# Performance work log

Hardware: AMD Instinct MI355X
Metric: run time of the kernel (lower is better)

The kernel has to match this reference:

```python
"""Hybrid bidirectional encoder trunk (DEPTH layers, Griffin-style parallel gated branches).

Per layer, with h = RMSNorm(x):
  [hy_in | qkv(3 dilation groups) | gate_logits] = h @ W_in          (one combined projection)
  y_hy  = x0 * BiLongConv(x1 * v)      Hyena order 2, centred width-3 short conv, implicit filters
  y_att = LSE-weighted mix over dilation groups of dilated sliding-window attention (rotary)
  x = x + ( sigmoid(g_hy) * (y_hy @ P_hy) + sigmoid(g_att) * (y_att @ P_att) ) @ W_o
  x = x + relu(RMSNorm(x) @ W1)^2 @ W2
followed by one final RMSNorm.
Input  x: (BATCH, SEQ, D_MODEL) float32.  Output: (BATCH, SEQ, D_MODEL).
"""
import math
import jax
import jax.numpy as jnp
from jax import lax

D_MODEL = 1024
BATCH = 16
SEQ = 2048
DEPTH = 2

HEAD_DIM = 64
ATTN_HEADS = 8
DILATED_GROUPS = ((128, 1), (512, 4), (2048, 16))
N_GROUPS = len(DILATED_GROUPS)
ATTN_WIDTH = ATTN_HEADS * HEAD_DIM
ROPE_THETA = 10000.0
NEG_INF = -1e30
HYENA_WIDTH = D_MODEL // 2
SHORT_CONV = 3
FILTER_BANDS = 16
FILTER_EMB_DIM = 1 + 2 * FILTER_BANDS
FILTER_HIDDEN = 64
FILTER_INNER = 2
DECAY_TARGET = 1e-2
FAST_DECAY_PCT = 0.3
SLOW_DECAY_PCT = 1.5
N_BRANCHES = 2
HY_IN_WIDTH = 3 * HYENA_WIDTH
QKV_WIDTH = N_GROUPS * 3 * ATTN_WIDTH
IN_WIDTH = HY_IN_WIDTH + QKV_WIDTH + N_BRANCHES * D_MODEL
D_FF = 4 * D_MODEL
RMS_EPS = 1e-6


def rmsnorm(x, gain):
    xf = x.astype(jnp.float32)
    y = xf * lax.rsqrt(jnp.mean(jnp.square(xf), axis=-1, keepdims=True) + RMS_EPS)
    return (y * gain.astype(jnp.float32)).astype(x.dtype)


def rotary(t, positions):
    half = t.shape[-1] // 2
    inv_freq = ROPE_THETA ** (-jnp.arange(half, dtype=jnp.float32) / half)
    ang = positions.astype(jnp.float32)[:, None] * inv_freq[None, :]
    cos = jnp.cos(ang)[None, :, None, :]
    sin = jnp.sin(ang)[None, :, None, :]
    tf = t.astype(jnp.float32)
    t1, t2 = tf[..., :half], tf[..., half:]
    return jnp.concatenate([t1 * cos - t2 * sin, t2 * cos + t1 * sin], axis=-1).astype(t.dtype)


def short_conv_centred(u, w, b):
    k_width = w.shape[0]
    s = u.shape[1]
    pad = k_width // 2
    up = jnp.pad(u, ((0, 0), (pad, k_width - 1 - pad), (0, 0)))
    out = b
    for tap in range(k_width):
        out = out + up[:, tap:tap + s] * w[tap]
    return out


def hyena_filters(length, w1, b1, w_inner, b_inner, w_out, freq):
    f32 = lambda a: a.astype(jnp.float32)
    n = jnp.arange(length, dtype=jnp.float32)
    t = n / max(length - 1, 1)
    bands = jnp.linspace(1e-4, FILTER_BANDS - 1, FILTER_BANDS, dtype=jnp.float32)
    ang = (2.0 * math.pi / length) * n[:, None] * bands[None, :]
    z = jnp.concatenate([t[:, None], jnp.cos(ang), -jnp.sin(ang)], axis=-1)
    fr = f32(freq)
    hid = jnp.sin(fr * (z @ f32(w1) + f32(b1)))
    for i in range(FILTER_INNER):
        hid = jnp.sin(fr * (hid @ f32(w_inner[i]) + f32(b_inner[i])))
    filt = (hid @ f32(w_out)).reshape(length, 2, HYENA_WIDTH)
    max_decay = math.log(DECAY_TARGET) / FAST_DECAY_PCT
    min_decay = math.log(DECAY_TARGET) / SLOW_DECAY_PCT
    deltas = jnp.abs(jnp.linspace(min_decay, max_decay, HYENA_WIDTH, dtype=jnp.float32))
    window = jnp.exp(-t[:, None] * deltas[None, :])
    filt = filt * window[:, None, :]
    return filt[:, 0], filt[:, 1]


def bidir_fftconv(u, h_fwd, h_bwd, d_skip):
    length, chans = u.shape[1], u.shape[2]
    n_fft = 2 * length
    kern = jnp.concatenate([h_fwd, jnp.zeros((1, chans), jnp.float32), h_bwd[:0:-1]], axis=0)
    uf = u.astype(jnp.float32)
    u_f = jnp.fft.rfft(uf, n=n_fft, axis=1)
    k_f = jnp.fft.rfft(kern, n=n_fft, axis=0)
    y = jnp.fft.irfft(u_f * k_f[None], n=n_fft, axis=1)[:, :length]
    return (y + uf * d_skip.astype(jnp.float32)).astype(u.dtype)


def dilated_window_attention(q, k, v, dilation, radius):
    b, s, h, e = q.shape
    n = s // dilation
    blk = radius
    nb = -(-n // blk)
    n_pad = nb * blk

    def to_sub(t):
        return t.reshape(b, n, dilation, h, e).transpose(0, 2, 1, 3, 4)

    def band(t):
        tp = jnp.pad(t, ((0, 0), (0, 0), (blk, n_pad - n + blk), (0, 0), (0, 0)))
        tp = tp.reshape(b, dilation, nb + 2, blk, h, e)
        return jnp.concatenate([tp[:, :, :-2], tp[:, :, 1:-1], tp[:, :, 2:]], axis=3)

    qs = jnp.pad(to_sub(q) * (HEAD_DIM ** -0.5), ((0, 0), (0, 0), (0, n_pad - n), (0, 0), (0, 0)))
    qb = qs.reshape(b, dilation, nb, blk, h, e)
    kb = band(to_sub(k))
    vb = band(to_sub(v))
    q_idx = jnp.arange(nb)[:, None] * blk + jnp.arange(blk)[None, :]
    k_idx = (jnp.arange(nb)[:, None] - 1) * blk + jnp.arange(3 * blk)[None, :]
    rel = k_idx[:, None, :] - q_idx[:, :, None]
    valid = (jnp.abs(rel) <= radius) & (k_idx[:, None, :] >= 0) & (k_idx[:, None, :] < n)
    scores = jnp.einsum('bdnqhe,bdnkhe->bdnhqk', qb, kb).astype(jnp.float32)
    scores = jnp.where(valid[None, None, :, None], scores, NEG_INF)
    lse = jax.nn.logsumexp(scores, axis=-1)
    probs = jnp.exp(scores - lse[..., None]).astype(v.dtype)
    out = jnp.einsum('bdnhqk,bdnkhe->bdnqhe', probs, vb)
    out = out.reshape(b, dilation, n_pad, h, e)[:, :, :n].transpose(0, 2, 1, 3, 4).reshape(b, s, h, e)
    lse = lse.transpose(0, 1, 2, 4, 3).reshape(b, dilation, n_pad, h)[:, :, :n]
    lse = lse.transpose(0, 2, 1, 3).reshape(b, s, h)
    return out, lse


def hybrid_mixer(hn, w_in, conv_w, conv_b, filt_w1, filt_b1, filt_w_inner, filt_b_inner,
                 filt_w_out, filt_freq, hy_skip, p_hy, p_att, w_o):
    b, s, _ = hn.shape
    proj = hn @ w_in
    hy_in = proj[..., :HY_IN_WIDTH]
    qkv = proj[..., HY_IN_WIDTH:HY_IN_WIDTH + QKV_WIDTH]
    gate_logits = proj[..., HY_IN_WIDTH + QKV_WIDTH:]

    u = short_conv_centred(hy_in, conv_w, conv_b)
    x0, x1, hv = jnp.split(u, 3, axis=-1)
    h_fwd, h_bwd = hyena_filters(s, filt_w1, filt_b1, filt_w_inner, filt_b_inner, filt_w_out, filt_freq)
    y_hy = x0 * bidir_fftconv(x1 * hv, h_fwd, h_bwd, hy_skip)

    qkv = qkv.reshape(b, s, N_GROUPS, 3, ATTN_HEADS, HEAD_DIM)
    positions = jnp.arange(s)
    outs, lses = [], []
    for g, (window, dilation) in enumerate(DILATED_GROUPS):
        q = rotary(qkv[:, :, g, 0], positions)
        k = rotary(qkv[:, :, g, 1], positions)
        o_g, lse_g = dilated_window_attention(q, k, qkv[:, :, g, 2], dilation, window // (2 * dilation))
        outs.append(o_g)
        lses.append(lse_g)
    group_w = jax.nn.softmax(jnp.stack(lses, axis=0), axis=0).astype(hn.dtype)
    y_att = jnp.einsum('gbsh,gbshe->bshe', group_w, jnp.stack(outs, axis=0)).reshape(b, s, ATTN_WIDTH)

    gates = jax.nn.sigmoid(gate_logits)
    g_hy, g_att = gates[..., :D_MODEL], gates[..., D_MODEL:]
    merged = g_hy * (y_hy @ p_hy) + g_att * (y_att @ p_att)
    return merged @ w_o


def setup_inputs(seed: int = 0) -> dict:
    key = jax.random.key(seed)
    ks = jax.random.split(key, 20)

    def normal(k, shape, scale):
        return jax.random.normal(k, shape, jnp.float32) * scale

    return {
        "x": normal(ks[0], (BATCH, SEQ, D_MODEL), 1.0),
        "norm_mix": 1.0 + normal(ks[1], (DEPTH, D_MODEL), 0.02),
        "w_in": normal(ks[2], (DEPTH, D_MODEL, IN_WIDTH), D_MODEL ** -0.5),
        "conv_w": normal(ks[3], (DEPTH, SHORT_CONV, HY_IN_WIDTH), SHORT_CONV ** -0.5),
        "conv_b": normal(ks[4], (DEPTH, HY_IN_WIDTH), 0.02),
        "filt_w1": normal(ks[5], (DEPTH, FILTER_EMB_DIM, FILTER_HIDDEN), FILTER_EMB_DIM ** -0.5),
        "filt_b1": normal(ks[6], (DEPTH, FILTER_HIDDEN), 0.02),
        "filt_w_inner": normal(ks[7], (DEPTH, FILTER_INNER, FILTER_HIDDEN, FILTER_HIDDEN), FILTER_HIDDEN ** -0.5),
        "filt_b_inner": normal(ks[8], (DEPTH, FILTER_INNER, FILTER_HIDDEN), 0.02),
        "filt_w_out": normal(ks[9], (DEPTH, FILTER_HIDDEN, 2 * HYENA_WIDTH), 0.1 * FILTER_HIDDEN ** -0.5),
        "filt_freq": 1.0 + normal(ks[10], (DEPTH, FILTER_HIDDEN), 0.02),
        "hy_skip": normal(ks[11], (DEPTH, HYENA_WIDTH), 0.5),
        "p_hy": normal(ks[12], (DEPTH, HYENA_WIDTH, D_MODEL), HYENA_WIDTH ** -0.5),
        "p_att": normal(ks[13], (DEPTH, ATTN_WIDTH, D_MODEL), ATTN_WIDTH ** -0.5),
        "w_o": normal(ks[14], (DEPTH, D_MODEL, D_MODEL), D_MODEL ** -0.5),
        "norm_ffn": 1.0 + normal(ks[15], (DEPTH, D_MODEL), 0.02),
        "w_ff1": normal(ks[16], (DEPTH, D_MODEL, D_FF), D_MODEL ** -0.5),
        "w_ff2": normal(ks[17], (DEPTH, D_FF, D_MODEL), D_FF ** -0.5),
        "norm_final": 1.0 + normal(ks[18], (D_MODEL,), 0.02),
    }


def reference(x, norm_mix, w_in, conv_w, conv_b, filt_w1, filt_b1, filt_w_inner, filt_b_inner,
              filt_w_out, filt_freq, hy_skip, p_hy, p_att, w_o, norm_ffn, w_ff1, w_ff2, norm_final):
    for layer in range(DEPTH):
        hn = rmsnorm(x, norm_mix[layer])
        x = x + hybrid_mixer(hn, w_in[layer], conv_w[layer], conv_b[layer], filt_w1[layer], filt_b1[layer],
                             filt_w_inner[layer], filt_b_inner[layer], filt_w_out[layer], filt_freq[layer],
                             hy_skip[layer], p_hy[layer], p_att[layer], w_o[layer])
        hn = rmsnorm(x, norm_ffn[layer])
        x = x + jnp.square(jax.nn.relu(hn @ w_ff1[layer])) @ w_ff2[layer]
    return rmsnorm(x, norm_final)
```

## Files before the change

kernel.hip:

```cpp
#include <hip/hip_runtime.h>
#include <hip/hip_cooperative_groups.h>
#include <cstdio>
#include <cstdint>
namespace cg = cooperative_groups;

namespace pg8 {
#define PG8_LAS __attribute__((address_space(3)))
typedef unsigned short bf16_t;
typedef short bf16x8 __attribute__((ext_vector_type(8)));
typedef float f32x4 __attribute__((ext_vector_type(4)));
typedef unsigned u32x4 __attribute__((ext_vector_type(4)));
constexpr int BM = 256, BK = 64, HALF = 128, HTB = HALF * BK * 2  , STAGE_BYTES = 8 * HTB, NXCD = 8, WGM = 8;

__host__ __device__ __forceinline__ int lds_byte(int r, int c) { const int st = (r >> 4) * 2 + (c >> 5), rr = r & 15, cc = c & 31, ob = rr * 64 + cc * 2; return st * 1024 + (ob ^ (((ob >> 9) & 1) << 5)); }
__host__ __device__ __forceinline__ void stage_rc(int b, int& R, int& C) { const int st = b / 1024, sb = b % 1024, swz = sb ^ (((sb >> 9) & 1) << 5); R = (st >> 1) * 16 + swz / 64; C = (st & 1) * 32 + (swz % 64) / 2; }
__host__ __device__ __forceinline__ int perm32(int rho) { const int n = rho >> 4, i = rho & 15; return 8 * (i >> 2) + 4 * n + (i & 3); }

struct Unit { int pm, pn, z; };
struct Gemm { const bf16_t* A; const bf16_t* Bt; const bf16_t* A1; const bf16_t* Bt1; int M, N, K; };

struct StaticOrder {
    int nM, nN, nwg, G, c;
    __host__ __device__ void init(int M, int N, int G_, int c_) { nM = M / BM; nN = N / BM; nwg = nM * nN; G = G_; c = c_; }
    __host__ __device__ bool next(int i, Unit& u) const {
// ... 325 lines not shown
struct Args {
    const float* in[19]; float* out; unsigned char* ws; int pad0, pad1;
};

__device__ __forceinline__ unsigned f2bf(float f) { unsigned u = __float_as_uint(f); return (u + 0x7fffu + ((u >> 16) & 1u)) >> 16; }
__device__ __forceinline__ unsigned pk2(float lo, float hi) { return f2bf(lo) | (f2bf(hi) << 16); }
__device__ __forceinline__ float bf2f(unsigned short b) { return __uint_as_float((unsigned)b << 16); }
__device__ __forceinline__ float wave_sum(float v) {
#pragma unroll
    for (int o = 1; o < 64; o <<= 1) v += __shfl_xor(v, o);
    return v;
}

__device__ __forceinline__ int win_src_col(int n) {
    const int t = n >> 8, j = n & 255;
    if (t < 6) return n;
    if (t >= 24) return 6144 + (n - 6144);
    int g, w, half;
    if (t < 12) { const int i = t - 6; g = i >> 1; w = 0; half = i & 1; }
    else { const int i = t - 12; g = i >> 2; w = 1 + ((i >> 1) & 1); half = i & 1; }
    int hh, d;
    if (w == 2) { hh = j >> 6; d = j & 63; }
    else { hh = (j & 127) >> 5; d = (j & 31) + ((j >> 7) << 5); }
    return 1536 + g * 1536 + w * 512 + (half * 4 + hh) * 64 + d;
}

__device__ __forceinline__ void transpose_item(const float* W, int K, int Nsrc, int s0, bf16* WT, int n0, int k0, const float* gain, LAS float* scr, int lane) {
    float tv[32];
#pragma unroll
    for (int i = 0; i < 32; ++i) { const int kk = 2 * i + (lane >> 5); tv[i] = W[(size_t)(k0 + kk) * Nsrc + s0 + (lane & 31)]; }
    const float gl = gain ? gain[k0 + lane] : 1.0f;
#pragma unroll
    for (int i = 0; i < 32; ++i) { const int kk = 2 * i + (lane >> 5); scr[kk * 33 + (lane & 31)] = tv[i] * __shfl(gl, kk); }
    asm volatile("s_waitcnt lgkmcnt(0)" ::: "memory");
    const int c = lane & 7;
#pragma unroll
    for (int j = 0; j < 4; ++j) { const int n = (lane >> 3) + 8 * j; const LAS float* s = scr + (8 * c) * 33 + n;
        v4u o; o.x = pk2(s[0 * 33], s[1 * 33]); o.y = pk2(s[2 * 33], s[3 * 33]); o.z = pk2(s[4 * 33], s[5 * 33]); o.w = pk2(s[6 * 33], s[7 * 33]);
        *(v4u*)(WT + (size_t)(n0 + n) * K + k0 + 8 * c) = o; }
    asm volatile("s_waitcnt lgkmcnt(0)" ::: "memory");
}

__device__ __forceinline__ void phase_prep_weights(const Args& a, int L, LAS unsigned char* lds, int tid, int lane, int wave, int G) {
    unsigned char* ws = a.ws;
    {
        const float* w1 = a.in[5] + (size_t)L * 33 * 64; const float* b1 = a.in[6] + L * 64;
        const float* wi = a.in[7] + (size_t)L * 2 * 64 * 64; const float* bi = a.in[8] + L * 2 * 64;
        const float* wout = a.in[9] + (size_t)L * 64 * 1024; const float* fr = a.in[10] + L * 64; const float* skip = a.in[11] + L * 512;
        bf16* Rg = (bf16*)(ws + WS_GF);
        const float min_decay = logf(1e-2f) / 1.5f, max_decay = logf(1e-2f) / 0.3f;
        LAS float* hb = (LAS float*)lds + wave * 64;
        LAS float* fbuf = (LAS float*)(lds + 4096);
        const float frl = fr[lane];
        for (int blk = blockIdx.x; blk < 256; blk += G) {
            int n = 8 * blk + wave + 1; if (n == 2048) n = 0;
            const float t = (float)n / 2047.0f;
            {
                float v = 0.f;
                if (lane == 0) v = t;
                else if (lane < 33) { const int k = (lane - 1) & 15; const float band = 1e-4f + (float)k * ((15.0f - 1e-4f) / 15.0f); const float ang = ((float)(2.0 * 3.14159265358979323846 / 2048.0) * (float)n) * band;
                       v = (lane <= 16) ? cosf(ang) : -sinf(ang); }
                hb[lane] = v;
            }
            float s = b1[lane];
#pragma unroll
            for (int e = 0; e < 33; ++e) s += hb[e] * w1[e * 64 + lane];
            float hcur = sinf(frl * s);
#pragma unroll 1
            for (int layer = 0; layer < 2; ++layer) {
                hb[lane] = hcur;
                float s2 = bi[layer * 64 + lane];
#pragma unroll
                for (int e = 0; e < 64; ++e) s2 += hb[e] * wi[layer * 4096 + e * 64 + lane];
                hcur = sinf(frl * s2);
            }
            hb[lane] = hcur;
            float o[16];
#pragma unroll
            for (int k = 0; k < 16; ++k) o[k] = 0.f;
#pragma unroll 4
            for (int e = 0; e < 64; ++e) { const float he = hb[e];
#pragma unroll
                for (int k = 0; k < 16; ++k) o[k] += he * wout[e * 1024 + 64 * k + lane]; }
#pragma unroll
            for (int k = 0; k < 16; ++k) {
                const int col = 64 * k + lane, c = col & 511;
                const float delta = fabsf(min_decay + (float)c * ((max_decay - min_decay) / 511.0f));
                fbuf[wave * 1024 + col] = o[k] * expf(-t * delta);
            }
            __syncthreads();
#pragma unroll
            for (int pp = 0; pp < 2; ++pp) {
                const int p = tid + 512 * pp, c = p & 511, dir = p >> 9;
                bf16* r0 = Rg + ((size_t)c * 2 + 0) * 4096; bf16* r1 = Rg + ((size_t)c * 2 + 1) * 4096;
#pragma unroll
                for (int wv = 0; wv < 8; ++wv) {
                    int nn = 8 * blk + wv + 1; float val = fbuf[wv * 1024 + dir * 512 + c]; int x;
                    if (nn == 2048) { if (dir != 0) continue; val += skip[c]; x = 2048; }
                    else x = dir ? 2048 + nn : 2048 - nn;
                    const bf16 hv = (bf16)f2bf(val); r0[x] = hv; r1[x - 1] = hv;
                }
            }
            __syncthreads();
        }
    }
    {
        LAS float* scr = (LAS float*)(lds + 40960 + wave * 8704);
        const int gw = blockIdx.x * NWAVES + wave, NGW = G * NWAVES;
        bf16* Wb = (bf16*)(ws + WS_W);
        const float* w_in = a.in[2] + (size_t)L * DM * NIN; const float* p_hy = a.in[12] + (size_t)L * 512 * DM; const float* p_att = a.in[13] + (size_t)L * 512 * DM;
        const float* w_o = a.in[14] + (size_t)L * DM * DM; const float* w1 = a.in[16] + (size_t)L * DM * DFF; const float* w2 = a.in[17] + (size_t)L * DFF * DM;
        const float* g_mix = a.in[1] + L * DM; const float* g_ffn = a.in[15] + L * DM;
        constexpr int I_IN = 16 * 256, I_P = 8 * 32, I_O = 16 * 32, I_1 = 16 * 128, I_2 = 64 * 32;
        constexpr int NITEMS = I_IN + 2 * I_P + I_O + I_1 + I_2;
        for (int it = gw; it < NITEMS; it += NGW) {
            int r = it;
            if (r < I_IN) { const int kb = r / 256, nb = r % 256; transpose_item(w_in, DM, NIN, win_src_col(nb * 32), Wb + W_IN / 2, nb * 32, kb * 64, g_mix, scr, lane); continue; } r -= I_IN;
            if (r < I_P) { const int kb = r / 32, nb = r % 32; transpose_item(p_hy, 512, DM, nb * 32, Wb + W_PHY / 2, nb * 32, kb * 64, nullptr, scr, lane); continue; } r -= I_P;
            if (r < I_P) { const int kb = r / 32, nb = r % 32; transpose_item(p_att, 512, DM, nb * 32, Wb + W_PATT / 2, nb * 32, kb * 64, nullptr, scr, lane); continue; } r -= I_P;
            if (r < I_O) { const int kb = r / 32, nb = r % 32; transpose_item(w_o, DM, DM, nb * 32, Wb + W_O / 2, nb * 32, kb * 64, nullptr, scr, lane); continue; } r -= I_O;
            if (r < I_1) { const int kb = r / 128, nb = r % 128; transpose_item(w1, DM, DFF, nb * 32, Wb + W_FF1 / 2, nb * 32, kb * 64, g_ffn, scr, lane); continue; } r -= I_1;
            { const int kb = r / 32, nb = r % 32; transpose_item(w2, DFF, DM, nb * 32, Wb + W_FF2 / 2, nb * 32, kb * 64, nullptr, scr, lane); }
        }
        if (L == 0) {
            const float* x = a.in[0]; bf16* xb = (bf16*)(ws + WS_XB); float* ssq = (float*)(ws + WS_SSQA);
            for (int m0 = gw; m0 < MTOK; m0 += 4 * NGW) {
                f32x4 v[4][4];
#pragma unroll
                for (int rr = 0; rr < 4; ++rr) { const f32x4* xr = (const f32x4*)(x + (size_t)(m0 + rr * NGW) * DM) + lane;
#pragma unroll
                    for (int j = 0; j < 4; ++j) v[rr][j] = xr[64 * j]; }
#pragma unroll
                for (int rr = 0; rr < 4; ++rr) { const int m = m0 + rr * NGW; float s = 0.f;
#pragma unroll
                    for (int j = 0; j < 4; ++j) s += (v[rr][j][0] * v[rr][j][0] + v[rr][j][1] * v[rr][j][1]) + (v[rr][j][2] * v[rr][j][2] + v[rr][j][3] * v[rr][j][3]);
                    s = wave_sum(s);
                    unsigned long long* o8 = (unsigned long long*)(xb + (size_t)m * DM) + lane;
#pragma unroll
                    for (int j = 0; j < 4; ++j) o8[64 * j] = (unsigned long long)pk2(v[rr][j][0], v[rr][j][1]) | ((unsigned long long)pk2(v[rr][j][2], v[rr][j][3]) << 32);
                    if (lane < 16) ssq[(size_t)m * 16 + lane] = (lane == 0) ? s : 0.f; }
            }
            float* rc = (float*)(ws + WS_ROPE); float* rsn = rc + 65536;
            for (int i = blockIdx.x * NTHR + tid; i < 65536; i += G * NTHR) {
                const int pos = i >> 5, f = i & 31;
                const float inv = powf(10000.0f, -(float)f / 32.0f);
                const float ang = (float)pos * inv;
                rc[i] = cosf(ang); rsn[i] = sinf(ang);
            }
        }
    }
}

__device__ __forceinline__ float bfe(const v4u& w, int e) { const unsigned d = (e >> 1) == 0 ? w.x : ((e >> 1) == 1 ? w.y : ((e >> 1) == 2 ? w.z : w.w)); return (e & 1) ? __uint_as_float(d & 0xffff0000u) : __uint_as_float(d << 16); }
__device__ __forceinline__ void phase_prep_u(const Args& a, int L, LAS unsigned char* lds, int tid, int G) {
    const bf16* hy = (const bf16*)(a.ws + WS_HY); bf16* ut = (bf16*)(a.ws + WS_UT); bf16* x0t = (bf16*)(a.ws + WS_X0T);
    const float* cw = a.in[3] + (size_t)L * 3 * 1536; const float* cb = a.in[4] + L * 1536;
    LAS unsigned short* tile = (LAS unsigned short*)lds;
    const int cc = blockIdx.x & 7, ml = tid >> 3, cg8 = tid & 7, c0 = cc * 64 + cg8 * 8;
    float wq[3][4][8];
#pragma unroll
    for (int ar = 0; ar < 3; ++ar)
#pragma unroll
        for (int e = 0; e < 8; ++e) { wq[ar][0][e] = cw[ar * 512 + c0 + e]; wq[ar][1][e] = cw[1536 + ar * 512 + c0 + e]; wq[ar][2][e] = cw[3072 + ar * 512 + c0 + e]; wq[ar][3][e] = cb[ar * 512 + c0 + e]; }
    for (int it = blockIdx.x >> 3; it < 512; it += (G >> 3)) {
        const int mc = it & 31, b = it >> 5, m = mc * 64 + ml;
        const bf16* r = hy + (size_t)(b * SEQ + m) * 1536 + c0;
        v4u d[3][3];
        const v4u zero = (v4u){0u, 0u, 0u, 0u};
#pragma unroll
        for (int ar = 0; ar < 3; ++ar) {
            d[ar][0] = (m > 0) ? *(const v4u*)(r - 1536 + ar * 512) : zero;
            d[ar][1] = *(const v4u*)(r + ar * 512);
            d[ar][2] = (m < SEQ - 1) ? *(const v4u*)(r + 1536 + ar * 512) : zero;
        }
#pragma unroll
        for (int e = 0; e < 8; ++e) {
            float cv[3];
#pragma unroll
            for (int ar = 0; ar < 3; ++ar) cv[ar] = wq[ar][3][e] + wq[ar][0][e] * bfe(d[ar][0], e) + wq[ar][1][e] * bfe(d[ar][1], e) + wq[ar][2][e] * bfe(d[ar][2], e);
            tile[(cg8 * 8 + e) * 72 + ml] = (unsigned short)f2bf(cv[1] * cv[2]);
            tile[4608 + (cg8 * 8 + e) * 72 + ml] = (unsigned short)f2bf(cv[0]);
        }
        __syncthreads();
        {
            const int c2 = tid >> 3, ch = tid & 7;
            const LAS unsigned* s = (const LAS unsigned*)(tile + c2 * 72 + ch * 8);
            v4u o; o.x = s[0]; o.y = s[1]; o.z = s[2]; o.w = s[3];
            *(v4u*)(ut + ((size_t)(cc * 64 + c2) * NBATCH + b) * SEQ + mc * 64 + ch * 8) = o;
            const LAS unsigned* s2 = s + 2304;
            v4u o2; o2.x = s2[0]; o2.y = s2[1]; o2.z = s2[2]; o2.w = s2[3];
            *(v4u*)(x0t + ((size_t)(cc * 64 + c2) * NBATCH + b) * SEQ + mc * 64 + ch * 8) = o2;
        }
        __syncthreads();
    }
}

__device__ __forceinline__ void phase_hyena_naive(const Args& a, int L, LAS unsigned char* lds, int tid, int G) {
    const bf16* hy = (const bf16*)(a.ws + WS_HY); const bf16* ut = (const bf16*)(a.ws + WS_UT); const float* Gf = (const float*)(a.ws + WS_GF);
    bf16* yhy = (bf16*)(a.ws + WS_YHY);
    const float* cw = a.in[3] + (size_t)L * 3 * 1536; const float* cb = a.in[4] + L * 1536;
    LAS float* Gs = (LAS float*)lds;
    LAS float* Us = Gs + 4096;
    for (int item = blockIdx.x; item < 2048; item += G) {
        const int c = item >> 2, bq = item & 3;
        for (int i = tid; i < 4096; i += NTHR) Gs[i] = (i == 0) ? 0.f : Gf[(size_t)c * 4096 + i];
        for (int i = tid; i < 8192; i += NTHR) { const int bl = i >> 11, m = i & 2047; Us[i] = bf2f(ut[((size_t)c * NBATCH + bq * 4 + bl) * SEQ + m]); }
        __syncthreads();
        const int bl = tid >> 7, tn = tid & 127;
        float acc[16];
#pragma unroll
        for (int i = 0; i < 16; ++i) acc[i] = 0.f;
        const LAS float* up = Us + bl * 2048;
        for (int m = 0; m < SEQ; ++m) {
            const float u = up[m];
            const LAS float* gp = Gs + (tn - m + 2048);
#pragma unroll
            for (int i = 0; i < 16; ++i) acc[i] += gp[128 * i] * u;
        }
        const int b = bq * 4 + bl;
        const float w0 = cw[c], w1 = cw[1536 + c], w2 = cw[3072 + c], b0 = cb[c];
#pragma unroll
        for (int i = 0; i < 16; ++i) {
            const int n = tn + 128 * i;
            const bf16* r = hy + (size_t)(b * SEQ + n) * 1536 + c;
            const float xm = (n > 0) ? bf2f(r[-1536]) : 0.f, xc = bf2f(r[0]), xp = (n < SEQ - 1) ? bf2f(r[1536]) : 0.f;
            const float x0 = b0 + w0 * xm + w1 * xc + w2 * xp;
            yhy[(size_t)(b * SEQ + n) * 512 + c] = (bf16)f2bf(x0 * acc[i]);
        }
        __syncthreads();
    }
}

__device__ __forceinline__ void phase_attn_naive(const Args& a, int half, int tid, int G) {
    bf16* Q = (bf16*)(a.ws + WS_Q); const bf16* KV = (const bf16*)(a.ws + WS_KV); float* lse = (float*)(a.ws + WS_LSE);
    for (int idx = blockIdx.x * NTHR + tid; idx < 3 * 8 * HALF_TOK; idx += G * NTHR) {
        const int g = idx / (8 * HALF_TOK), t = idx % (8 * HALF_TOK), h = t / HALF_TOK, tokl = t % HALF_TOK;
        const int dil = (g == 0) ? 1 : (g == 1 ? 4 : 16);
        const int token = half * HALF_TOK + tokl, s = token & 2047;
        bf16* qp = Q + (size_t)token * 1536 + g * 512 + h * 64;
        float q[64], o[64];
#pragma unroll
        for (int i = 0; i < 8; ++i) { const v4u w = *(const v4u*)(qp + 8 * i);
            q[8 * i + 0] = __uint_as_float(w.x << 16); q[8 * i + 1] = __uint_as_float(w.x & 0xffff0000u); q[8 * i + 2] = __uint_as_float(w.y << 16); q[8 * i + 3] = __uint_as_float(w.y & 0xffff0000u);
            q[8 * i + 4] = __uint_as_float(w.z << 16); q[8 * i + 5] = __uint_as_float(w.z & 0xffff0000u); q[8 * i + 6] = __uint_as_float(w.w << 16); q[8 * i + 7] = __uint_as_float(w.w & 0xffff0000u); }
#pragma unroll
        for (int i = 0; i < 64; ++i) o[i] = 0.f;
        float mx = -1e30f, l = 0.f;
        for (int j = -64; j <= 64; ++j) {
            const int sp = s + j * dil;
            if (sp < 0 || sp >= SEQ) continue;
            const bf16* kp = KV + (size_t)(tokl + j * dil) * 3072 + g * 1024 + h * 64;
            float sc = 0.f;
#pragma unroll
            for (int i = 0; i < 8; ++i) { const v4u w = *(const v4u*)(kp + 8 * i);
                sc += q[8 * i + 0] * __uint_as_float(w.x << 16) + q[8 * i + 1] * __uint_as_float(w.x & 0xffff0000u) + q[8 * i + 2] * __uint_as_float(w.y << 16) + q[8 * i + 3] * __uint_as_float(w.y & 0xffff0000u)
                    + q[8 * i + 4] * __uint_as_float(w.z << 16) + q[8 * i + 5] * __uint_as_float(w.z & 0xffff0000u) + q[8 * i + 6] * __uint_as_float(w.w << 16) + q[8 * i + 7] * __uint_as_float(w.w & 0xffff0000u); }
            const float mn = fmaxf(mx, sc), corr = exp2f(mx - mn), p = exp2f(sc - mn);
            l = l * corr + p; mx = mn;
            const bf16* vp = kp + 512;
#pragma unroll
            for (int i = 0; i < 8; ++i) { const v4u w = *(const v4u*)(vp + 8 * i);
                o[8 * i + 0] = o[8 * i + 0] * corr + p * __uint_as_float(w.x << 16); o[8 * i + 1] = o[8 * i + 1] * corr + p * __uint_as_float(w.x & 0xffff0000u);
                o[8 * i + 2] = o[8 * i + 2] * corr + p * __uint_as_float(w.y << 16); o[8 * i + 3] = o[8 * i + 3] * corr + p * __uint_as_float(w.y & 0xffff0000u);
                o[8 * i + 4] = o[8 * i + 4] * corr + p * __uint_as_float(w.z << 16); o[8 * i + 5] = o[8 * i + 5] * corr + p * __uint_as_float(w.z & 0xffff0000u);
                o[8 * i + 6] = o[8 * i + 6] * corr + p * __uint_as_float(w.w << 16); o[8 * i + 7] = o[8 * i + 7] * corr + p * __uint_as_float(w.w & 0xffff0000u); }
        }
        const float inv = 1.0f / l;
#pragma unroll
        for (int i = 0; i < 8; ++i) { v4u w; w.x = pk2(o[8 * i] * inv, o[8 * i + 1] * inv); w.y = pk2(o[8 * i + 2] * inv, o[8 * i + 3] * inv); w.z = pk2(o[8 * i + 4] * inv, o[8 * i + 5] * inv); w.w = pk2(o[8 * i + 6] * inv, o[8 * i + 7] * inv);
            *(v4u*)(qp + 8 * i) = w; }
        lse[((size_t)g * MTOK + token) * 8 + h] = mx + log2f(l);
    }
}

__device__ __forceinline__ void phase_combine(const Args& a, int tid, int G) {
    const bf16* Q = (const bf16*)(a.ws + WS_Q); const float* lse = (const float*)(a.ws + WS_LSE); bf16* ya = (bf16*)(a.ws + WS_YATT);
    for (int idx = blockIdx.x * NTHR + tid; idx < MTOK * 64; idx += G * NTHR) {
        const int token = idx >> 6, ch = idx & 63, h = ch >> 3;
        const float l0 = lse[((size_t)0 * MTOK + token) * 8 + h], l1 = lse[((size_t)1 * MTOK + token) * 8 + h], l2 = lse[((size_t)2 * MTOK + token) * 8 + h];
        const float mx = fmaxf(l0, fmaxf(l1, l2));
        float w0 = exp2f(l0 - mx), w1 = exp2f(l1 - mx), w2 = exp2f(l2 - mx);
        const float inv = 1.0f / (w0 + w1 + w2); w0 *= inv; w1 *= inv; w2 *= inv;
        const bf16* p = Q + (size_t)token * 1536 + ch * 8;
        const v4u a0 = *(const v4u*)p, a1 = *(const v4u*)(p + 512), a2 = *(const v4u*)(p + 1024);
        v4u o;
#define CMB(f) pk2(w0 * __uint_as_float(a0.f << 16) + w1 * __uint_as_float(a1.f << 16) + w2 * __uint_as_float(a2.f << 16), \
                   w0 * __uint_as_float(a0.f & 0xffff0000u) + w1 * __uint_as_float(a1.f & 0xffff0000u) + w2 * __uint_as_float(a2.f & 0xffff0000u))
        o.x = CMB(x); o.y = CMB(y); o.z = CMB(z); o.w = CMB(w);
#undef CMB
        *(v4u*)(ya + (size_t)token * 512 + ch * 8) = o;
    }
}

__device__ __forceinline__ void phase_final_norm(const Args& a, int lane, int wave, int G) {
    float* x = a.out; const float* gain = a.in[18];
    const int gw = blockIdx.x * NWAVES + wave, NGW = G * NWAVES;
    for (int m = gw; m < MTOK; m += NGW) {
        f32x4* xr = (f32x4*)(x + (size_t)m * DM) + lane;
        f32x4 v[4]; float s = 0.f;
#pragma unroll
        for (int j = 0; j < 4; ++j) { v[j] = xr[64 * j]; s += (v[j][0] * v[j][0] + v[j][1] * v[j][1]) + (v[j][2] * v[j][2] + v[j][3] * v[j][3]); }
        s = wave_sum(s);
        const float rs = 1.0f / sqrtf(s * (1.0f / 1024.0f) + 1e-6f);
#pragma unroll
        for (int j = 0; j < 4; ++j) { const f32x4 gn = *((const f32x4*)gain + lane + 64 * j); xr[64 * j] = v[j] * rs * gn; }
    }
}

typedef short bf16x8 __attribute__((ext_vector_type(8)));
typedef short s16x4 __attribute__((ext_vector_type(4)));
constexpr int HY_UROW = 4112, HY_ROFF = 16 * HY_UROW, HY_RSTRIDE = 8192 + 64;
__device__ __forceinline__ bf16x8 ld_frag4(const LAS unsigned char* p) {
    const LAS unsigned* q = (const LAS unsigned*)p; v4u d; d.x = q[0]; d.y = q[1]; d.z = q[2]; d.w = q[3]; return __builtin_bit_cast(bf16x8, d);
}
__device__ __forceinline__ void phase_hyena_mfma(const Args& a, LAS unsigned char* lds, int tid, int G, bool dummy = false) {
    const bf16* ut = (const bf16*)(a.ws + WS_UT); const bf16* Rg = (const bf16*)(a.ws + WS_GF); bf16* x0t = (bf16*)(a.ws + WS_X0T);
    const int lane = tid & 63, w = __builtin_amdgcn_readfirstlane(tid >> 6), i16 = lane & 15, kq = lane >> 4;
    const int base = (w >> 1) * 512 + (w & 1) * 16, cp = i16 & 1;
    const int lane_const = (2048 - base - i16 + 8 * kq - cp) >> 1;
    const LAS unsigned char* pA15 = lds + HY_ROFF + cp * HY_RSTRIDE + 4 * (lane_const - 240);
    const LAS unsigned char* pB = lds + i16 * HY_UROW + kq * 16;
    v4u pre[10];
#define HY_ISSUE(chn) do { _Pragma("unroll") for (int k_ = 0; k_ < 8; ++k_) { const int i_ = tid + NTHR * k_, b_ = i_ >> 8, ck_ = i_ & 255; pre[k_] = *(const v4u*)(ut + ((size_t)(chn) * NBATCH + b_) * SEQ + ck_ * 8); } \
        _Pragma("unroll") for (int k_ = 0; k_ < 2; ++k_) { const int i_ = tid + NTHR * k_, c2_ = i_ >> 9, ck_ = i_ & 511; pre[8 + k_] = *(const v4u*)(Rg + ((size_t)(chn) * 2 + c2_) * 4096 + ck_ * 8); } } while (0)
    for (int ch = blockIdx.x; ch < HYW; ch += G) {
        HY_ISSUE(ch);
#pragma unroll
        for (int k = 0; k < 8; ++k) { const int i = tid + NTHR * k, b = i >> 8, ck = i & 255; *(LAS v4u*)(lds + b * HY_UROW + ck * 16) = pre[k]; }
#pragma unroll
        for (int k = 0; k < 2; ++k) { const int i = tid + NTHR * k, c2 = i >> 9, ck = i & 511; *(LAS v4u*)(lds + HY_ROFF + c2 * HY_RSTRIDE + ck * 16) = pre[8 + k]; }
        __syncthreads();
        f32x4 acc[16]; bf16x8 W[16];
#pragma unroll
        for (int i = 0; i < 16; ++i) acc[i] = (f32x4){0.f, 0.f, 0.f, 0.f};
#pragma unroll
        for (int j = 1; j < 16; ++j) W[j] = ld_frag4(pA15 + 64 * (15 - j));
        W[0] = W[1];
#pragma unroll 1
        for (int tt = 0; tt < 4; ++tt) {
            const LAS unsigned char* pa = pA15 + 64 * 15 + 1024 * tt; const LAS unsigned char* pb = pB + 1024 * tt;
#pragma unroll
            for (int s = 0; s < 16; ++s) {
                W[(16 - s) & 15] = ld_frag4(pa + 64 * s);
                const bf16x8 Bf = *(const LAS bf16x8*)(pb + 64 * s);
#pragma unroll
                for (int i = 0; i < 16; ++i) acc[i] = __builtin_amdgcn_mfma_f32_16x16x32_bf16(W[(i - s) & 15], Bf, acc[i], 0, 0, 0);
            }
        }
        bf16* xo = x0t + ((size_t)ch * NBATCH + i16) * SEQ + base + 4 * kq;
#pragma unroll
        for (int i = 0; i < 16; ++i) {
            typedef unsigned u32x2v __attribute__((ext_vector_type(2)));
            const u32x2v xv = *(const u32x2v*)(xo + 32 * i);
            u32x2v o; o.x = pk2(__uint_as_float(xv.x << 16) * acc[i][0], __uint_as_float(xv.x & 0xffff0000u) * acc[i][1]);
            o.y = pk2(__uint_as_float(xv.y << 16) * acc[i][2], __uint_as_float(xv.y & 0xffff0000u) * acc[i][3]);
            if (!dummy) *(u32x2v*)(xo + 32 * i) = o; else *(u32x2v*)((bf16*)(a.ws + WS_YHY) + (size_t)tid * 64 + 4 * i) = o;
        }
        __syncthreads();
    }
}

__device__ __forceinline__ void phase_transpose_y(const Args& a, LAS unsigned char* lds, int tid, int G) {
    const bf16* yt = (const bf16*)(a.ws + WS_X0T); bf16* yhy = (bf16*)(a.ws + WS_YHY);
    LAS unsigned short* tile = (LAS unsigned short*)lds;
    for (int item = blockIdx.x; item < 4096; item += G) {
        const int cc = item & 7, mc = (item >> 3) & 31, b = item >> 8;
        { const int c2 = tid >> 3, ck = tid & 7;
          const v4u v = *(const v4u*)(yt + ((size_t)(cc * 64 + c2) * NBATCH + b) * SEQ + mc * 64 + ck * 8);
          LAS unsigned* t4 = (LAS unsigned*)(tile + c2 * 72 + ck * 8); t4[0] = v.x; t4[1] = v.y; t4[2] = v.z; t4[3] = v.w; }
        __syncthreads();
        { const int nl = tid >> 3, cg8 = tid & 7; const LAS unsigned short* s = tile + (cg8 * 8) * 72 + nl;
          v4u o; o.x = s[0] | ((unsigned)s[72] << 16); o.y = s[144] | ((unsigned)s[216] << 16); o.z = s[288] | ((unsigned)s[360] << 16); o.w = s[432] | ((unsigned)s[504] << 16);
          *(v4u*)(yhy + (size_t)(b * SEQ + mc * 64 + nl) * 512 + cc * 64 + cg8 * 8) = o; }
        __syncthreads();
    }
}

constexpr int AT_ROWS = 272, AT_RS = 144, AT_VOFF = AT_ROWS * AT_RS;
__device__ __forceinline__ void phase_attn_mfma(const Args& a, int half, LAS unsigned char* lds, int tid, int G, bool dummy = false) {
    bf16* Q = (bf16*)(a.ws + WS_Q); const bf16* KV = (const bf16*)(a.ws + WS_KV); float* lse = (float*)(a.ws + WS_LSE);
    const int lane = tid & 63, w = __builtin_amdgcn_readfirstlane(tid >> 6), q16 = lane & 15, kq = lane >> 4;
    v4u pre[9];
#define AT_DECODE(unit_) const int g = (unit_) >> 10, u = (unit_) & 1023, sub = u & 15, h = (u >> 4) & 7, bl = u >> 7; int dil, n, r, qb; \
        if (g == 0) { dil = 1; n = 2048; r = 0; qb = sub; } else if (g == 1) { dil = 4; n = 512; r = sub >> 2; qb = sub & 3; } else { dil = 16; n = 128; r = sub; qb = 0; } \
        const int q0 = qb * 128, kb0 = q0 - 64; (void)kb0; (void)q0;
#define AT_ISSUE(unit_) do { AT_DECODE(unit_) _Pragma("unroll") for (int k_ = 0; k_ < 9; ++k_) { const int i_ = tid + NTHR * k_; \
            const int which_ = (i_ >= AT_ROWS * 8) ? 1 : 0, j_ = i_ - which_ * AT_ROWS * 8, rr_ = j_ >> 3, ck_ = j_ & 7, key_ = kb0 + rr_; \
            pre[k_] = (v4u){0u, 0u, 0u, 0u}; \
            if (i_ < 2 * AT_ROWS * 8 && key_ >= 0 && key_ < n) pre[k_] = *(const v4u*)(KV + (size_t)(bl * SEQ + key_ * dil + r) * 3072 + g * 1024 + which_ * 512 + h * 64 + ck_ * 8); } } while (0)
    if ((int)blockIdx.x < 3072) AT_ISSUE((int)blockIdx.x);
    for (int unit = blockIdx.x; unit < 3072; unit += G) {
#pragma unroll
        for (int k = 0; k < 9; ++k) { const int i = tid + NTHR * k; const int which = (i >= AT_ROWS * 8) ? 1 : 0, j = i - which * AT_ROWS * 8, rr = j >> 3, ck = j & 7;
            if (i < 2 * AT_ROWS * 8) *(LAS v4u*)(lds + which * AT_VOFF + rr * AT_RS + ck * 16) = pre[k]; }
        __syncthreads();
        if (unit + G < 3072) AT_ISSUE(unit + G);
        AT_DECODE(unit)
        {
            const int i0 = q0 + 16 * w;
            const int token = half * HALF_TOK + bl * SEQ + (i0 + q16) * dil + r;
            bf16* qp = Q + (size_t)token * 1536 + g * 512 + h * 64;
            bf16* op = dummy ? (bf16*)(a.ws + WS_YHY) + (size_t)(tid & 511) * 64 : qp;
            const bf16x8 Qf0 = *(const bf16x8*)(qp + 8 * kq), Qf1 = *(const bf16x8*)(qp + 32 + 8 * kq);
            f32x4 acc[4];
#pragma unroll
            for (int dt = 0; dt < 4; ++dt) acc[dt] = (f32x4){0.f, 0.f, 0.f, 0.f};
            float mrun = -1e30f, lrun = 0.f;
            const LAS unsigned char* kbase = lds + (16 * w + q16) * AT_RS + 16 * kq;
            const LAS unsigned char* vbase = lds + AT_VOFF + (16 * w + 4 * kq + (q16 >> 2)) * AT_RS + 8 * (q16 & 3);
#pragma unroll 1
            for (int st = 0; st < 5; ++st) {
                f32x4 s[2];
#pragma unroll
                for (int hh = 0; hh < 2; ++hh) {
                    const int kt = 2 * st + hh;
                    const LAS unsigned char* kp = kbase + kt * 16 * AT_RS;
                    const bf16x8 K0 = *(const LAS bf16x8*)kp, K1 = *(const LAS bf16x8*)(kp + 64);
                    f32x4 z = (f32x4){0.f, 0.f, 0.f, 0.f};
                    z = __builtin_amdgcn_mfma_f32_16x16x32_bf16(K0, Qf0, z, 0, 0, 0);
                    z = __builtin_amdgcn_mfma_f32_16x16x32_bf16(K1, Qf1, z, 0, 0, 0);
#pragma unroll
                    for (int e = 0; e < 4; ++e) {
                        const int rel = 16 * kt - 64 + 4 * kq + e - q16, j = i0 + q16 + rel;
                        const bool ok = (rel >= -64) && (rel <= 64) && (j >= 0) && (j < n);
                        z[e] = ok ? z[e] : -1e30f;
                    }
                    s[hh] = z;
                }
                float mx = fmaxf(fmaxf(fmaxf(s[0][0], s[0][1]), fmaxf(s[0][2], s[0][3])), fmaxf(fmaxf(s[1][0], s[1][1]), fmaxf(s[1][2], s[1][3])));
                mx = fmaxf(mx, __shfl_xor(mx, 16)); mx = fmaxf(mx, __shfl_xor(mx, 32));
                const float mn = fmaxf(mrun, mx), corr = exp2f(mrun - mn);
                mrun = mn;
                float p[8], ps = 0.f;
#pragma unroll
                for (int e = 0; e < 4; ++e) { p[e] = exp2f(s[0][e] - mn); p[4 + e] = exp2f(s[1][e] - mn); ps += p[e] + p[4 + e]; }
                lrun = lrun * corr + ps;
                v4u pw; pw.x = pk2(p[0], p[1]); pw.y = pk2(p[2], p[3]); pw.z = pk2(p[4], p[5]); pw.w = pk2(p[6], p[7]);
                const bf16x8 Pf = __builtin_bit_cast(bf16x8, pw);
#pragma unroll
                for (int dt = 0; dt < 4; ++dt) {
                    const LAS unsigned char* vp = vbase + 32 * st * AT_RS + 32 * dt;
                    const s16x4 v0 = __builtin_amdgcn_ds_read_tr16_b64_v4i16((LAS s16x4*)vp);
                    const s16x4 v1 = __builtin_amdgcn_ds_read_tr16_b64_v4i16((LAS s16x4*)(vp + 16 * AT_RS));
                    const bf16x8 Vf = (bf16x8){v0[0], v0[1], v0[2], v0[3], v1[0], v1[1], v1[2], v1[3]};
                    acc[dt] = acc[dt] * corr;
                    acc[dt] = __builtin_amdgcn_mfma_f32_16x16x32_bf16(Vf, Pf, acc[dt], 0, 0, 0);
                }
            }
            lrun += __shfl_xor(lrun, 16); lrun += __shfl_xor(lrun, 32);
            const float inv = 1.0f / lrun;
            typedef unsigned u32x2v __attribute__((ext_vector_type(2)));
#pragma unroll
            for (int dt = 0; dt < 4; ++dt) {
                u32x2v o; o.x = pk2(acc[dt][0] * inv, acc[dt][1] * inv); o.y = pk2(acc[dt][2] * inv, acc[dt][3] * inv);
                *(u32x2v*)(op + 16 * dt + 4 * kq) = o;
            }
            if (kq == 0 && !dummy) lse[((size_t)g * MTOK + token) * 8 + h] = mrun + log2f(lrun);
        }
        __syncthreads();
    }
}

#define XB_TMO      128
#define XB_XCNT(j)  (256  + 64 * (j))
#define XB_XSUB(j)  (1280 + 64 * (j))
#define XB_XGEN(j)  (2304 + 64 * (j))
#define XB_TOP      3328
#define XB_TOPGEN   3392
#define XCD_BAR_WORDS 3456
#define XB_SPIN_CAP (1u << 18)

__device__ __forceinline__ unsigned xb_ld(unsigned* p)              { return __hip_atomic_load(p, __ATOMIC_RELAXED, __HIP_MEMORY_SCOPE_AGENT); }
__device__ __forceinline__ unsigned xb_add(unsigned* p, unsigned v) { return __hip_atomic_fetch_add(p, v, __ATOMIC_RELAXED, __HIP_MEMORY_SCOPE_AGENT); }
__device__ __forceinline__ unsigned xb_xcc_id() { return (unsigned)__builtin_amdgcn_s_getreg((3 << 11) | 20) & 0xFu; }
#define XB_SPIN(cond, bar) do { unsigned _sp = 0; while (cond) { __builtin_amdgcn_s_sleep(1); \
    if ((++_sp & 255u) == 0u) { if (xb_ld(&(bar)[XB_TMO])) break; if (_sp > XB_SPIN_CAP) { atomicAdd(&(bar)[XB_TMO], 1u); break; } } } } while (0)

struct XcdBarrier {
    unsigned* bar; unsigned x;
    volatile LAS unsigned* st;
};

__device__ __forceinline__ XcdBarrier xcd_barrier_post(unsigned* bar, volatile LAS unsigned* st) {
    XcdBarrier b; b.bar = bar; b.x = xb_xcc_id(); b.st = st;
    if (threadIdx.x == 0) (void)xb_add(&bar[XB_XCNT(b.x)], 1u);
    return b;
}
__device__ __forceinline__ void xcd_barrier_complete(unsigned* bar, unsigned x, unsigned& nloc, unsigned& nx) {
    const unsigned G = gridDim.x * gridDim.y * gridDim.z;
    unsigned sum, cnt, mine, sp = 0u;
    for (;;) {
        sum = 0u; cnt = 0u; mine = 0u;
#pragma unroll
        for (unsigned j = 0; j < 16; ++j) { const unsigned c = xb_ld(&bar[XB_XCNT(j)]); sum += c; cnt += (c > 0u) ? 1u : 0u; mine = (j == x) ? c : mine; }
        if (sum == G) break;
        __builtin_amdgcn_s_sleep(1);
        if ((++sp & 255u) == 0u) { if (xb_ld(&bar[XB_TMO])) break; if (sp > XB_SPIN_CAP) { atomicAdd(&bar[XB_TMO], 1u); break; } }
    }
    nloc = mine > 0u ? mine : 1u; nx = cnt > 0u ? cnt : 1u;
}

__device__ __forceinline__ void xcd_barrier(const XcdBarrier& b) {
    asm volatile("s_waitcnt vmcnt(0)" ::: "memory");
    __syncthreads();
    if (threadIdx.x == 0) {
        unsigned* bar = b.bar;
        __builtin_amdgcn_s_waitcnt(0);
// ... 161 lines not shown
```

Before: 4.194 ms.

## Prefetch loads across phases, skip interior masking, restructure filter output matmul

Several unrelated changes land together. The implicit-filter output projection now shares the hidden vectors of all 8 waves through LDS, so each wave loads a slice of wout once and reuses it for 8 positions. Software prefetching of the next item's global loads is added to the short-conv, transpose_y and attention phases, with Q fragments loaded together with K/V. Attention skips the mask on interior tiles, skips the fully out-of-window tile kt==9, and switches to hardware exp2 and packed bf16 conversion. It also adds compile-time probe repeat loops that default to off, and more registers may lower occupancy.

```diff
diff --git a/kernel.hip b/kernel.hip
--- a/kernel.hip
+++ b/kernel.hip
@@ -401,6 +401,13 @@
         LAS float* hb = (LAS float*)lds + wave * 64;
         LAS float* fbuf = (LAS float*)(lds + 4096);
         const float frl = fr[lane];
+#ifndef PROBE_PWF
+#define PROBE_PWF 0
+#endif
+#ifndef PROBE_PWT
+#define PROBE_PWT 0
+#endif
+        _Pragma("unroll 1") for (int repf = 0; repf < 1 + PROBE_PWF; ++repf)
         for (int blk = blockIdx.x; blk < 256; blk += G) {
             int n = 8 * blk + wave + 1; if (n == 2048) n = 0;
             const float t = (float)n / 2047.0f;
@@ -423,19 +430,25 @@
                 for (int e = 0; e < 64; ++e) s2 += hb[e] * wi[layer * 4096 + e * 64 + lane];
                 hcur = sinf(frl * s2);
             }
-            hb[lane] = hcur;
-            float o[16];
-#pragma unroll
-            for (int k = 0; k < 16; ++k) o[k] = 0.f;
-#pragma unroll 4
-            for (int e = 0; e < 64; ++e) { const float he = hb[e];
-#pragma unroll
-                for (int k = 0; k < 16; ++k) o[k] += he * wout[e * 1024 + 64 * k + lane]; }
-#pragma unroll
-            for (int k = 0; k < 16; ++k) {
-                const int col = 64 * k + lane, c = col & 511;
+            LAS float* hT = (LAS float*)(lds + 2048);
+            hT[lane * 8 + wave] = hcur;
+            __syncthreads();
+            float o[8][2];
+#pragma unroll
+            for (int p = 0; p < 8; ++p) { o[p][0] = 0.f; o[p][1] = 0.f; }
+#pragma unroll 8
+            for (int e = 0; e < 64; ++e) {
+                const f32x4 ha = *(const LAS f32x4*)(hT + e * 8), hc = *(const LAS f32x4*)(hT + e * 8 + 4);
+                const float w0 = wout[e * 1024 + 128 * wave + lane], w1v = wout[e * 1024 + 128 * wave + 64 + lane];
+#pragma unroll
+                for (int p = 0; p < 4; ++p) { o[p][0] += ha[p] * w0; o[p][1] += ha[p] * w1v; o[4 + p][0] += hc[p] * w0; o[4 + p][1] += hc[p] * w1v; }
+            }
+#pragma unroll
+            for (int j = 0; j < 2; ++j) {
+                const int col = 128 * wave + 64 * j + lane, c = col & 511;
                 const float delta = fabsf(min_decay + (float)c * ((max_decay - min_decay) / 511.0f));
-                fbuf[wave * 1024 + col] = o[k] * expf(-t * delta);
+#pragma unroll
+                for (int p = 0; p < 8; ++p) { int np = 8 * blk + p + 1; if (np == 2048) np = 0; const float tp = (float)np / 2047.0f; fbuf[p * 1024 + col] = o[p][j] * expf(-tp * delta); }
             }
             __syncthreads();
 #pragma unroll
@@ -462,6 +475,7 @@
         const float* g_mix = a.in[1] + L * DM; const float* g_ffn = a.in[15] + L * DM;
         constexpr int I_IN = 16 * 256, I_P = 8 * 32, I_O = 16 * 32, I_1 = 16 * 128, I_2 = 64 * 32;
         constexpr int NITEMS = I_IN + 2 * I_P + I_O + I_1 + I_2;
+        _Pragma("unroll 1") for (int rept = 0; rept < 1 + PROBE_PWT; ++rept)
         for (int it = gw; it < NITEMS; it += NGW) {
             int r = it;
             if (r < I_IN) { const int kb = r / 256, nb = r % 256; transpose_item(w_in, DM, NIN, win_src_col(nb * 32), Wb + W_IN / 2, nb * 32, kb * 64, g_mix, scr, lane); continue; } r -= I_IN;
@@ -511,17 +525,18 @@
     for (int ar = 0; ar < 3; ++ar)
 #pragma unroll
         for (int e = 0; e < 8; ++e) { wq[ar][0][e] = cw[ar * 512 + c0 + e]; wq[ar][1][e] = cw[1536 + ar * 512 + c0 + e]; wq[ar][2][e] = cw[3072 + ar * 512 + c0 + e]; wq[ar][3][e] = cb[ar * 512 + c0 + e]; }
+    v4u dn[3][3];
+    const v4u zero = (v4u){0u, 0u, 0u, 0u};
+#define PU_LOAD(it_) do { const int m_ = ((it_) & 31) * 64 + ml; const bf16* r_ = hy + (size_t)(((it_) >> 5) * SEQ + m_) * 1536 + c0; \
+        _Pragma("unroll") for (int ar_ = 0; ar_ < 3; ++ar_) { dn[ar_][0] = (m_ > 0) ? *(const v4u*)(r_ - 1536 + ar_ * 512) : zero; dn[ar_][1] = *(const v4u*)(r_ + ar_ * 512); \
+            dn[ar_][2] = (m_ < SEQ - 1) ? *(const v4u*)(r_ + 1536 + ar_ * 512) : zero; } } while (0)
+    if ((int)(blockIdx.x >> 3) < 512) PU_LOAD((int)(blockIdx.x >> 3));
     for (int it = blockIdx.x >> 3; it < 512; it += (G >> 3)) {
-        const int mc = it & 31, b = it >> 5, m = mc * 64 + ml;
-        const bf16* r = hy + (size_t)(b * SEQ + m) * 1536 + c0;
+        const int mc = it & 31, b = it >> 5;
         v4u d[3][3];
-        const v4u zero = (v4u){0u, 0u, 0u, 0u};
-#pragma unroll
-        for (int ar = 0; ar < 3; ++ar) {
-            d[ar][0] = (m > 0) ? *(const v4u*)(r - 1536 + ar * 512) : zero;
-            d[ar][1] = *(const v4u*)(r + ar * 512);
-            d[ar][2] = (m < SEQ - 1) ? *(const v4u*)(r + 1536 + ar * 512) : zero;
-        }
+#pragma unroll
+        for (int ar = 0; ar < 3; ++ar) { d[ar][0] = dn[ar][0]; d[ar][1] = dn[ar][1]; d[ar][2] = dn[ar][2]; }
+        if (it + (G >> 3) < 512) PU_LOAD(it + (G >> 3));
 #pragma unroll
         for (int e = 0; e < 8; ++e) {
             float cv[3];
@@ -624,6 +639,7 @@
 
 __device__ __forceinline__ void phase_combine(const Args& a, int tid, int G) {
     const bf16* Q = (const bf16*)(a.ws + WS_Q); const float* lse = (const float*)(a.ws + WS_LSE); bf16* ya = (bf16*)(a.ws + WS_YATT);
+#pragma unroll 4
     for (int idx = blockIdx.x * NTHR + tid; idx < MTOK * 64; idx += G * NTHR) {
         const int token = idx >> 6, ch = idx & 63, h = ch >> 3;
         const float l0 = lse[((size_t)0 * MTOK + token) * 8 + h], l1 = lse[((size_t)1 * MTOK + token) * 8 + h], l2 = lse[((size_t)2 * MTOK + token) * 8 + h];
@@ -712,12 +728,16 @@
 __device__ __forceinline__ void phase_transpose_y(const Args& a, LAS unsigned char* lds, int tid, int G) {
     const bf16* yt = (const bf16*)(a.ws + WS_X0T); bf16* yhy = (bf16*)(a.ws + WS_YHY);
     LAS unsigned short* tile = (LAS unsigned short*)lds;
+#define TY_LOAD(item_) (*(const v4u*)(yt + ((size_t)(((item_) & 7) * 64 + (tid >> 3)) * NBATCH + ((item_) >> 8)) * SEQ + (((item_) >> 3) & 31) * 64 + (tid & 7) * 8))
+    v4u vnext = (v4u){0u, 0u, 0u, 0u};
+    if ((int)blockIdx.x < 4096) vnext = TY_LOAD((int)blockIdx.x);
     for (int item = blockIdx.x; item < 4096; item += G) {
         const int cc = item & 7, mc = (item >> 3) & 31, b = item >> 8;
         { const int c2 = tid >> 3, ck = tid & 7;
-          const v4u v = *(const v4u*)(yt + ((size_t)(cc * 64 + c2) * NBATCH + b) * SEQ + mc * 64 + ck * 8);
+          const v4u v = vnext;
           LAS unsigned* t4 = (LAS unsigned*)(tile + c2 * 72 + ck * 8); t4[0] = v.x; t4[1] = v.y; t4[2] = v.z; t4[3] = v.w; }
         __syncthreads();
+        if (item + G < 4096) vnext = TY_LOAD(item + G);
         { const int nl = tid >> 3, cg8 = tid & 7; const LAS unsigned short* s = tile + (cg8 * 8) * 72 + nl;
           v4u o; o.x = s[0] | ((unsigned)s[72] << 16); o.y = s[144] | ((unsigned)s[216] << 16); o.z = s[288] | ((unsigned)s[360] << 16); o.w = s[432] | ((unsigned)s[504] << 16);
           *(v4u*)(yhy + (size_t)(b * SEQ + mc * 64 + nl) * 512 + cc * 64 + cg8 * 8) = o; }
@@ -729,11 +749,12 @@
 __device__ __forceinline__ void phase_attn_mfma(const Args& a, int half, LAS unsigned char* lds, int tid, int G, bool dummy = false) {
     bf16* Q = (bf16*)(a.ws + WS_Q); const bf16* KV = (const bf16*)(a.ws + WS_KV); float* lse = (float*)(a.ws + WS_LSE);
     const int lane = tid & 63, w = __builtin_amdgcn_readfirstlane(tid >> 6), q16 = lane & 15, kq = lane >> 4;
-    v4u pre[9];
+    v4u pre[9]; bf16x8 Qn0, Qn1;
 #define AT_DECODE(unit_) const int g = (unit_) >> 10, u = (unit_) & 1023, sub = u & 15, h = (u >> 4) & 7, bl = u >> 7; int dil, n, r, qb; \
         if (g == 0) { dil = 1; n = 2048; r = 0; qb = sub; } else if (g == 1) { dil = 4; n = 512; r = sub >> 2; qb = sub & 3; } else { dil = 16; n = 128; r = sub; qb = 0; } \
         const int q0 = qb * 128, kb0 = q0 - 64; (void)kb0; (void)q0;
-#define AT_ISSUE(unit_) do { AT_DECODE(unit_) _Pragma("unroll") for (int k_ = 0; k_ < 9; ++k_) { const int i_ = tid + NTHR * k_; \
+#define AT_ISSUE(unit_) do { AT_DECODE(unit_) { const bf16* qn_ = Q + (size_t)(half * HALF_TOK + bl * SEQ + (q0 + 16 * w + q16) * dil + r) * 1536 + g * 512 + h * 64; Qn0 = *(const bf16x8*)(qn_ + 8 * kq); Qn1 = *(const bf16x8*)(qn_ + 32 + 8 * kq); } \
+        _Pragma("unroll") for (int k_ = 0; k_ < 9; ++k_) { const int i_ = tid + NTHR * k_; \
             const int which_ = (i_ >= AT_ROWS * 8) ? 1 : 0, j_ = i_ - which_ * AT_ROWS * 8, rr_ = j_ >> 3, ck_ = j_ & 7, key_ = kb0 + rr_; \
             pre[k_] = (v4u){0u, 0u, 0u, 0u}; \
             if (i_ < 2 * AT_ROWS * 8 && key_ >= 0 && key_ < n) pre[k_] = *(const v4u*)(KV + (size_t)(bl * SEQ + key_ * dil + r) * 3072 + g * 1024 + which_ * 512 + h * 64 + ck_ * 8); } } while (0)
@@ -742,6 +763,7 @@
 #pragma unroll
         for (int k = 0; k < 9; ++k) { const int i = tid + NTHR * k; const int which = (i >= AT_ROWS * 8) ? 1 : 0, j = i - which * AT_ROWS * 8, rr = j >> 3, ck = j & 7;
             if (i < 2 * AT_ROWS * 8) *(LAS v4u*)(lds + which * AT_VOFF + rr * AT_RS + ck * 16) = pre[k]; }
+        const bf16x8 Qf0 = Qn0, Qf1 = Qn1;
         __syncthreads();
         if (unit + G < 3072) AT_ISSUE(unit + G);
         AT_DECODE(unit)
@@ -750,11 +772,11 @@
             const int token = half * HALF_TOK + bl * SEQ + (i0 + q16) * dil + r;
             bf16* qp = Q + (size_t)token * 1536 + g * 512 + h * 64;
             bf16* op = dummy ? (bf16*)(a.ws + WS_YHY) + (size_t)(tid & 511) * 64 : qp;
-            const bf16x8 Qf0 = *(const bf16x8*)(qp + 8 * kq), Qf1 = *(const bf16x8*)(qp + 32 + 8 * kq);
             f32x4 acc[4];
 #pragma unroll
             for (int dt = 0; dt < 4; ++dt) acc[dt] = (f32x4){0.f, 0.f, 0.f, 0.f};
             float mrun = -1e30f, lrun = 0.f;
+            const bool edge = (i0 < 64) || (i0 + 80 > n);
             const LAS unsigned char* kbase = lds + (16 * w + q16) * AT_RS + 16 * kq;
             const LAS unsigned char* vbase = lds + AT_VOFF + (16 * w + 4 * kq + (q16 >> 2)) * AT_RS + 8 * (q16 & 3);
 #pragma unroll 1
@@ -763,28 +785,30 @@
 #pragma unroll
                 for (int hh = 0; hh < 2; ++hh) {
                     const int kt = 2 * st + hh;
+                    if (kt == 9) { s[hh] = (f32x4){-1e30f, -1e30f, -1e30f, -1e30f}; continue; }
                     const LAS unsigned char* kp = kbase + kt * 16 * AT_RS;
                     const bf16x8 K0 = *(const LAS bf16x8*)kp, K1 = *(const LAS bf16x8*)(kp + 64);
                     f32x4 z = (f32x4){0.f, 0.f, 0.f, 0.f};
                     z = __builtin_amdgcn_mfma_f32_16x16x32_bf16(K0, Qf0, z, 0, 0, 0);
                     z = __builtin_amdgcn_mfma_f32_16x16x32_bf16(K1, Qf1, z, 0, 0, 0);
+                    if (kt == 0 || kt == 8 || edge) {
 #pragma unroll
                     for (int e = 0; e < 4; ++e) {
                         const int rel = 16 * kt - 64 + 4 * kq + e - q16, j = i0 + q16 + rel;
                         const bool ok = (rel >= -64) && (rel <= 64) && (j >= 0) && (j < n);
                         z[e] = ok ? z[e] : -1e30f;
-                    }
+                    } }
                     s[hh] = z;
                 }
                 float mx = fmaxf(fmaxf(fmaxf(s[0][0], s[0][1]), fmaxf(s[0][2], s[0][3])), fmaxf(fmaxf(s[1][0], s[1][1]), fmaxf(s[1][2], s[1][3])));
                 mx = fmaxf(mx, __shfl_xor(mx, 16)); mx = fmaxf(mx, __shfl_xor(mx, 32));
-                const float mn = fmaxf(mrun, mx), corr = exp2f(mrun - mn);
+                const float mn = fmaxf(mrun, mx), corr = __builtin_amdgcn_exp2f(mrun - mn);
                 mrun = mn;
                 float p[8], ps = 0.f;
 #pragma unroll
-                for (int e = 0; e < 4; ++e) { p[e] = exp2f(s[0][e] - mn); p[4 + e] = exp2f(s[1][e] - mn); ps += p[e] + p[4 + e]; }
+                for (int e = 0; e < 4; ++e) { p[e] = __builtin_amdgcn_exp2f(s[0][e] - mn); p[4 + e] = __builtin_amdgcn_exp2f(s[1][e] - mn); ps += p[e] + p[4 + e]; }
                 lrun = lrun * corr + ps;
-                v4u pw; pw.x = pk2(p[0], p[1]); pw.y = pk2(p[2], p[3]); pw.z = pk2(p[4], p[5]); pw.w = pk2(p[6], p[7]);
+                v4u pw; pw.x = pg8::cvt_pk_bf16(p[0], p[1]); pw.y = pg8::cvt_pk_bf16(p[2], p[3]); pw.z = pg8::cvt_pk_bf16(p[4], p[5]); pw.w = pg8::cvt_pk_bf16(p[6], p[7]);
                 const bf16x8 Pf = __builtin_bit_cast(bf16x8, pw);
 #pragma unroll
                 for (int dt = 0; dt < 4; ++dt) {
@@ -801,7 +825,7 @@
             typedef unsigned u32x2v __attribute__((ext_vector_type(2)));
 #pragma unroll
             for (int dt = 0; dt < 4; ++dt) {
-                u32x2v o; o.x = pk2(acc[dt][0] * inv, acc[dt][1] * inv); o.y = pk2(acc[dt][2] * inv, acc[dt][3] * inv);
+                u32x2v o; o.x = pg8::cvt_pk_bf16(acc[dt][0] * inv, acc[dt][1] * inv); o.y = pg8::cvt_pk_bf16(acc[dt][2] * inv, acc[dt][3] * inv);
                 *(u32x2v*)(op + 16 * dt + 4 * kq) = o;
             }
             if (kq == 0 && !dummy) lse[((size_t)g * MTOK + token) * 8 + h] = mrun + log2f(lrun);
```

New measurement: 3.819 ms. 1.1x faster.
